# Performance work log

Measured on AMD Instinct MI355X. Metric: run time of the kernel, lower is better.

Reference implementation:

```python
import math
import jax
import jax.numpy as jnp
from jax import lax

D_MODEL = 1024
BATCH = 32
SEQ = 2048
DEPTH = 4

GRID_W = 64
CTX_LEN = 256

N_MIXERS = 3
N_A_LAYERS = (DEPTH + 2) // N_MIXERS
N_B_LAYERS = (DEPTH + 1) // N_MIXERS
N_C_LAYERS = DEPTH // N_MIXERS

BLOCK = 128
WINDOW = 128
BAND = BLOCK + 2 * WINDOW

A_HEAD_DIM = 64
A_HEADS = D_MODEL // A_HEAD_DIM
A_KV_HEADS = A_HEADS // 4
A_GROUP = A_HEADS // A_KV_HEADS
A_Q_DIM = A_HEADS * A_HEAD_DIM
A_KV_DIM = A_KV_HEADS * A_HEAD_DIM
A_QKV_DIM = A_Q_DIM + 2 * A_KV_DIM

CHUNK = 128
B_WIDTH = D_MODEL
B_GROUPS = 8
B_GROUP_W = B_WIDTH // B_GROUPS

C_HEAD_DIM = 128
C_HEADS = D_MODEL // C_HEAD_DIM
C_KV_HEADS = C_HEADS // 2
C_GROUP = C_HEADS // C_KV_HEADS
C_Q_DIM = C_HEADS * C_HEAD_DIM
C_KV_DIM = C_KV_HEADS * C_HEAD_DIM
C_QKV_DIM = C_Q_DIM + 2 * C_KV_DIM

FFN_HIDDEN = int(math.ceil(8 * D_MODEL / 3 / 256)) * 256

ROPE_THETA = 10000.0
RMS_EPS = 1e-6
LN_EPS = 1e-5
NEG_INF = -1e30


def rmsnorm(x, g):
    xf = x.astype(jnp.float32)
    y = xf * lax.rsqrt(jnp.mean(xf * xf, axis=-1, keepdims=True) + RMS_EPS)
    return (y * g.astype(jnp.float32)).astype(x.dtype)


def layernorm(x, g, b):
    xf = x.astype(jnp.float32)
    mu = jnp.mean(xf, axis=-1, keepdims=True)
    var = jnp.mean(jnp.square(xf - mu), axis=-1, keepdims=True)
    y = (xf - mu) * lax.rsqrt(var + LN_EPS)
    return (y * g.astype(jnp.float32) + b.astype(jnp.float32)).astype(x.dtype)


def modulate(h, shift, scale):
    return h * (1 + scale) + shift


def axial_rope_tables(n_tokens, head_dim):
    rows = n_tokens // GRID_W
    row_pos = jnp.repeat(jnp.arange(rows, dtype=jnp.float32), GRID_W)
    col_pos = jnp.tile(jnp.arange(GRID_W, dtype=jnp.float32), rows)
    n_freq = head_dim // 4
    inv_freq = ROPE_THETA ** (-jnp.arange(n_freq, dtype=jnp.float32) / n_freq)
    angles = jnp.concatenate([row_pos[:, None] * inv_freq, col_pos[:, None] * inv_freq], axis=-1)
    return jnp.cos(angles), jnp.sin(angles)


def apply_rope(x, cos, sin):
    xf = x.astype(jnp.float32)
    x1, x2 = jnp.split(xf, 2, axis=-1)
    c = cos[None, :, None, :]
    s = sin[None, :, None, :]
    return jnp.concatenate([x1 * c - x2 * s, x2 * c + x1 * s], axis=-1).astype(x.dtype)


def joint_softmax_attend(logit_parts, value_parts, sink=None):
    sizes = [p.shape[-1] for p in logit_parts]
    logits = jnp.concatenate([p.astype(jnp.float32) for p in logit_parts], axis=-1)
    if sink is not None:
        sink_col = jnp.broadcast_to(sink.astype(jnp.float32)[None, :, :, None, None], logits.shape[:-1] + (1,))
        logits = jnp.concatenate([logits, sink_col], axis=-1)
    probs = jax.nn.softmax(logits, axis=-1)
    out = None
    offset = 0
    for size, v in zip(sizes, value_parts):
        p = probs[..., offset:offset + size].astype(v.dtype)
        term = jnp.einsum('bhgqk,bkhd->bqhgd', p, v)
        out = term if out is None else out + term
        offset += size
    return out


def window_sink_mixer(h_lat, h_ctx, w_qkv, w_o, sink, cos, sin, ctx_out):
    bsz, n, _ = h_lat.shape
    n_ctx = h_ctx.shape[1]
    nb = n // BLOCK
    scale = A_HEAD_DIM ** -0.5
    q, k, v = jnp.split(h_lat @ w_qkv, [A_Q_DIM, A_Q_DIM + A_KV_DIM], axis=-1)
    q = apply_rope(q.reshape(bsz, n, A_HEADS, A_HEAD_DIM), cos, sin) * scale
    k = apply_rope(k.reshape(bsz, n, A_KV_HEADS, A_HEAD_DIM), cos, sin)
    v = v.reshape(bsz, n, A_KV_HEADS, A_HEAD_DIM)
    k_c, v_c = jnp.split(h_ctx @ w_qkv[:, A_Q_DIM:], 2, axis=-1)
    k_c = k_c.reshape(bsz, n_ctx, A_KV_HEADS, A_HEAD_DIM)
    v_c = v_c.reshape(bsz, n_ctx, A_KV_HEADS, A_HEAD_DIM)
    sink_g = sink.reshape(A_KV_HEADS, A_GROUP)

    qb = jnp.moveaxis(q.reshape(bsz, nb, BLOCK, A_KV_HEADS, A_GROUP, A_HEAD_DIM), 1, 0)
    pad = ((0, 0), (WINDOW, WINDOW), (0, 0), (0, 0))
    kp = jnp.pad(k, pad)
    vp = jnp.pad(v, pad)

    def attend_block(args):
        q_blk, blk = args
        start = blk * BLOCK
        k_band = lax.dynamic_slice_in_dim(kp, start, BAND, axis=1)
        v_band = lax.dynamic_slice_in_dim(vp, start, BAND, axis=1)
        qpos = start + jnp.arange(BLOCK)
        kpos = start - WINDOW + jnp.arange(BAND)
        mask = (jnp.abs(qpos[:, None] - kpos[None, :]) <= WINDOW) & (kpos[None, :] >= 0) & (kpos[None, :] < n)
        s_band = jnp.einsum('bqhgd,bkhd->bhgqk', q_blk, k_band).astype(jnp.float32)
        s_band = jnp.where(mask, s_band, NEG_INF)
        s_ctx = jnp.einsum('bqhgd,bkhd->bhgqk', q_blk, k_c)
        return joint_softmax_attend([s_band, s_ctx], [v_band, v_c], sink_g)

    o = lax.map(attend_block, (qb, jnp.arange(nb)))
    y_lat = jnp.moveaxis(o, 0, 1).reshape(bsz, n, A_Q_DIM) @ w_o
    y_ctx = None
    if ctx_out:
        q_c = (h_ctx @ w_qkv[:, :A_Q_DIM]).reshape(bsz, n_ctx, A_KV_HEADS, A_GROUP, A_HEAD_DIM) * scale
        s_cc = jnp.einsum('bqhgd,bkhd->bhgqk', q_c, k_c)
        y_ctx = joint_softmax_attend([s_cc], [v_c], sink_g).reshape(bsz, n_ctx, A_Q_DIM) @ w_o
    return y_lat, y_ctx


def chunk_gmlp(h, w_in, b_in, ln_g, ln_b, w_s, b_s, w_o):
    bsz, n, _ = h.shape
    z = jax.nn.gelu(h @ w_in + b_in, approximate=False)
    u, v = jnp.split(z, 2, axis=-1)
    v = layernorm(v, ln_g, ln_b).reshape(bsz, n // CHUNK, CHUNK, B_GROUPS, B_GROUP_W)
    mixed = jnp.einsum('gpq,bnqgc->bnpgc', w_s, v) + b_s.T[None, None, :, :, None]
    return (u * mixed.reshape(bsz, n, B_WIDTH)) @ w_o


def chunk_gmlp_mixer(h_lat, h_ctx, w_in, b_in, ln_g, ln_b, w_s, b_s, w_o, ctx_out):
    y_lat = chunk_gmlp(h_lat, w_in, b_in, ln_g, ln_b, w_s, b_s, w_o)
    y_ctx = chunk_gmlp(h_ctx, w_in, b_in, ln_g, ln_b, w_s, b_s, w_o) if ctx_out else None
    return y_lat, y_ctx


def global_qknorm_mixer(h_lat, h_ctx, w_qkv, w_o, q_g, k_g, cos, sin, ctx_out):
    bsz, n, _ = h_lat.shape
    n_ctx = h_ctx.shape[1]
    nb = n // BLOCK
    scale = C_HEAD_DIM ** -0.5
    q, k, v = jnp.split(h_lat @ w_qkv, [C_Q_DIM, C_Q_DIM + C_KV_DIM], axis=-1)
    q = apply_rope(rmsnorm(q.reshape(bsz, n, C_HEADS, C_HEAD_DIM), q_g), cos, sin) * scale
    k = apply_rope(rmsnorm(k.reshape(bsz, n, C_KV_HEADS, C_HEAD_DIM), k_g), cos, sin)
    v = v.reshape(bsz, n, C_KV_HEADS, C_HEAD_DIM)
    k_c, v_c = jnp.split(h_ctx @ w_qkv[:, C_Q_DIM:], 2, axis=-1)
    k_c = rmsnorm(k_c.reshape(bsz, n_ctx, C_KV_HEADS, C_HEAD_DIM), k_g)
    v_c = v_c.reshape(bsz, n_ctx, C_KV_HEADS, C_HEAD_DIM)

    qb = jnp.moveaxis(q.reshape(bsz, nb, BLOCK, C_KV_HEADS, C_GROUP, C_HEAD_DIM), 1, 0)

    def attend_block(q_blk):
        s_lat = jnp.einsum('bqhgd,bkhd->bhgqk', q_blk, k)
        s_ctx = jnp.einsum('bqhgd,bkhd->bhgqk', q_blk, k_c)
        return joint_softmax_attend([s_lat, s_ctx], [v, v_c])

    o = lax.map(attend_block, qb)
    y_lat = jnp.moveaxis(o, 0, 1).reshape(bsz, n, C_Q_DIM) @ w_o
    y_ctx = None
    if ctx_out:
        q_c = rmsnorm((h_ctx @ w_qkv[:, :C_Q_DIM]).reshape(bsz, n_ctx, C_HEADS, C_HEAD_DIM), q_g) * scale
        q_c = q_c.reshape(bsz, n_ctx, C_KV_HEADS, C_GROUP, C_HEAD_DIM)
        s_cc = jnp.einsum('bqhgd,bkhd->bhgqk', q_c, k_c)
        y_ctx = joint_softmax_attend([s_cc], [v_c]).reshape(bsz, n_ctx, C_Q_DIM) @ w_o
    return y_lat, y_ctx


def swiglu(h, w_in, w_out):
    gate, up = jnp.split(h @ w_in, 2, axis=-1)
    return (jax.nn.silu(gate) * up) @ w_out


def setup_inputs(seed: int = 0) -> dict:
    key = jax.random.key(seed)
    ks = jax.random.split(key, 24)

    def nrm(k, shape, scale):
        return jax.random.normal(k, shape, jnp.float32) * scale

    d = D_MODEL
    return {
        'x': nrm(ks[0], (BATCH, SEQ, d), 1.0),
        'c': nrm(ks[1], (BATCH, d), 1.0),
        'ctx': nrm(ks[2], (BATCH, CTX_LEN, d), 1.0),
        'c_ctx': nrm(ks[3], (d,), 1.0),
        'ada_w': nrm(ks[4], (DEPTH, d, 6 * d), 0.5 * d ** -0.5),
        'ada_b': nrm(ks[5], (DEPTH, 6 * d), 0.01),
        'norm_g': 1.0 + nrm(ks[6], (DEPTH, 4, d), 0.01),
        'ffn_w_in': nrm(ks[7], (DEPTH, d, 2 * FFN_HIDDEN), d ** -0.5),
        'ffn_w_out': nrm(ks[8], (DEPTH, FFN_HIDDEN, d), FFN_HIDDEN ** -0.5),
        'a_w_qkv': nrm(ks[9], (N_A_LAYERS, d, A_QKV_DIM), d ** -0.5),
        'a_w_o': nrm(ks[10], (N_A_LAYERS, A_Q_DIM, d), A_Q_DIM ** -0.5),
        'a_sink': nrm(ks[11], (N_A_LAYERS, A_HEADS), 0.5),
        'b_w_in': nrm(ks[12], (N_B_LAYERS, d, 2 * B_WIDTH), d ** -0.5),
        'b_b_in': nrm(ks[13], (N_B_LAYERS, 2 * B_WIDTH), 0.01),
        'b_ln_g': 1.0 + nrm(ks[14], (N_B_LAYERS, B_WIDTH), 0.01),
        'b_ln_b': nrm(ks[15], (N_B_LAYERS, B_WIDTH), 0.01),
        'b_w_s': nrm(ks[16], (N_B_LAYERS, B_GROUPS, CHUNK, CHUNK), CHUNK ** -0.5),
        'b_b_s': 1.0 + nrm(ks[17], (N_B_LAYERS, B_GROUPS, CHUNK), 0.02),
        'b_w_o': nrm(ks[18], (N_B_LAYERS, B_WIDTH, d), B_WIDTH ** -0.5),
        'c_w_qkv': nrm(ks[19], (N_C_LAYERS, d, C_QKV_DIM), d ** -0.5),
        'c_w_o': nrm(ks[20], (N_C_LAYERS, C_Q_DIM, d), C_Q_DIM ** -0.5),
        'c_q_g': 1.0 + nrm(ks[21], (N_C_LAYERS, C_HEAD_DIM), 0.01),
        'c_k_g': 1.0 + nrm(ks[22], (N_C_LAYERS, C_HEAD_DIM), 0.01),
    }


def reference(x, c, ctx, c_ctx, ada_w, ada_b, norm_g, ffn_w_in, ffn_w_out,
              a_w_qkv, a_w_o, a_sink,
              b_w_in, b_b_in, b_ln_g, b_ln_b, b_w_s, b_b_s, b_w_o,
              c_w_qkv, c_w_o, c_q_g, c_k_g):
    n = x.shape[1]
    cos_a, sin_a = axial_rope_tables(n, A_HEAD_DIM)
    cos_c, sin_c = axial_rope_tables(n, C_HEAD_DIM)
    silu_c = jax.nn.silu(c)
    silu_cc = jax.nn.silu(c_ctx)
    ctx_s = ctx
    for i in range(DEPTH):
        ctx_out = i < DEPTH - 1
        kind = i % N_MIXERS
        j = i // N_MIXERS
        mod_l = silu_c @ ada_w[i] + ada_b[i]
        mod_c = silu_cc @ ada_w[i] + ada_b[i]
        sh_ml, sc_ml, g_ml, sh_fl, sc_fl, g_fl = [m[:, None, :] for m in jnp.split(mod_l, 6, axis=-1)]
        sh_mc, sc_mc, g_mc, sh_fc, sc_fc, g_fc = jnp.split(mod_c, 6, axis=-1)

# ... rest of the reference not shown
```

## Files before the change

kernel.hip:

```cpp
#include <hip/hip_runtime.h>
#include <hip/hip_cooperative_groups.h>
#include <cstdio>
#include <cstdint>
namespace cg = cooperative_groups;
namespace pg8 {
#define PG8_LAS __attribute__((address_space(3)))
typedef unsigned short bf16_t;
typedef short bf16x8 __attribute__((ext_vector_type(8)));
typedef float f32x4 __attribute__((ext_vector_type(4)));
typedef unsigned u32x4 __attribute__((ext_vector_type(4)));
constexpr int BM = 256, BK = 64, HALF = 128, HTB = HALF * BK * 2  , STAGE_BYTES = 8 * HTB, NXCD = 8, WGM = 8;

__host__ __device__ __forceinline__ int lds_byte(int r, int c) { const int st = (r >> 4) * 2 + (c >> 5), rr = r & 15, cc = c & 31, ob = rr * 64 + cc * 2; return st * 1024 + (ob ^ (((ob >> 9) & 1) << 5)); }
__host__ __device__ __forceinline__ void stage_rc(int b, int& R, int& C) { const int st = b / 1024, sb = b % 1024, swz = sb ^ (((sb >> 9) & 1) << 5); R = (st >> 1) * 16 + swz / 64; C = (st & 1) * 32 + (swz % 64) / 2; }
__host__ __device__ __forceinline__ int perm32(int rho) { const int n = rho >> 4, i = rho & 15; return 8 * (i >> 2) + 4 * n + (i & 3); }

struct Unit { int pm, pn; };
struct Gemm { const bf16_t* A; const bf16_t* Bt; int M, N, K; };

struct StaticOrder {
    int nM, nN, nwg, G, c;
    __host__ __device__ void init(int M, int N, int G_, int c_) { nM = M / BM; nN = N / BM; nwg = nM * nN; G = G_; c = c_; }
    __host__ __device__ bool next(int i, Unit& u) const {
        const long L = (long)i * G + c; if (L >= nwg) return false;
// ... 331 lines not shown
#pragma unroll
        for (int j = 0; j < 4; ++j) { qf[d0][j] *= rstd * g0[j]; qf[d0][4 + j] *= rstd * g1[j]; } }
    }
    if (u.qpos0 >= 0) {
      const int pos = u.qpos0 + wid * 32 + r32;
      const float* cp = u.cosT + (long)pos * (DH / 2) + hi * 8; const float* sp = u.sinT + (long)pos * (DH / 2) + hi * 8;
#pragma unroll
      for (int d0 = 0; d0 < NB / 2; ++d0) {
        const f32x4 c0 = *(const f32x4*)(cp + d0 * 16), c1 = *(const f32x4*)(cp + d0 * 16 + 4), s0 = *(const f32x4*)(sp + d0 * 16), s1 = *(const f32x4*)(sp + d0 * 16 + 4);
#pragma unroll
        for (int j = 0; j < 8; ++j) { const float c = j < 4 ? c0[j & 3] : c1[j & 3], s = j < 4 ? s0[j & 3] : s1[j & 3];
          const float x1 = qf[d0][j], x2 = qf[d0 + NB / 2][j]; qf[d0][j] = x1 * c - x2 * s; qf[d0 + NB / 2][j] = x2 * c + x1 * s; }
      }
    }
#pragma unroll
    for (int d0 = 0; d0 < NB; ++d0) { u32x4 w = {cvtpk(qf[d0][0], qf[d0][1]), cvtpk(qf[d0][2], qf[d0][3]), cvtpk(qf[d0][4], qf[d0][5]), cvtpk(qf[d0][6], qf[d0][7])}; qr[d0] = *reinterpret_cast<bf16x8*>(&w); }
  }
  const int sr = DH == 128 ? (tid >> 4) : (tid >> 3), sc = DH == 128 ? (tid & 15) * 8 : (tid & 7) * 8;
  const int vb0 = (int)(uintptr_t)V_lds + v_rd_base(lane);
  struct { bf16x8 v[NLD], k[NLD]; } st_[SDEPTH];
  const int qp = u.qpos0 + wid * 32 + r32;
#define TROW(t) ((t) < u.nctx ? u.ctx_row0 + 64 * (t) : u.lat_row0 + u.band_kp0 + 64 * ((t) - u.nctx))
#define TKP(t) (u.band_kp0 + 64 * ((t) - u.nctx))
#define SLOAD(i, t) do { const long row_ = TROW(t); _Pragma("unroll") for (int l_ = 0; l_ < NLD; ++l_) { \
    st_[i].v[l_] = *reinterpret_cast<const bf16x8*>(u.Vc + (row_ + sr + 32 * l_) * PITCH + sc); st_[i].k[l_] = *reinterpret_cast<const bf16x8*>(u.Kc + (row_ + sr + 32 * l_) * PITCH + sc); } } while (0)
#define SWRITE(b, i) do { _Pragma("unroll") for (int l_ = 0; l_ < NLD; ++l_) { *(bf16x8*)(V_lds + (b) * TB + v_st<DH>(sr + 32 * l_, sc)) = st_[i].v[l_]; \
    *(bf16x8*)(K_lds + (b) * TB + kswz<DH>(sr + 32 * l_, sc * 2)) = st_[i].k[l_]; } } while (0)
#define SWAIT() do { if constexpr (SDEPTH == 1) asm volatile("s_waitcnt vmcnt(0)" ::: "memory"); else if constexpr (NLD == 2) asm volatile("s_waitcnt vmcnt(4)" ::: "memory"); else asm volatile("s_waitcnt vmcnt(2)" ::: "memory"); } while (0)
#define RESC(a) do { if (__any((a) < 1.f)) { if (hi == 0) al_l[r32] = (a); asm volatile("s_waitcnt lgkmcnt(0)" ::: "memory"); \
    _Pragma("unroll") for (int d = 0; d < NO; ++d) _Pragma("unroll") for (int r = 0; r < 16; ++r) o[d][r] *= al_l[crow(r, hi)]; } } while (0)
#define AMASK(P0, P1, t) do { if constexpr (MASK) { if ((t) >= u.nctx) wmask(P0, P1, TKP(t), qp, hi); } } while (0)
  f32x16 pA0, pA1, pB0, pB1; float mnA, mnB, alA, alB; bf16x8 pa0, pa1, pa2, pa3; const int NT = u.NT;
  constexpr int SE = 0, SO = SDEPTH - 1;
  SLOAD(SE, 0); asm volatile("s_waitcnt vmcnt(0)" ::: "memory"); SWRITE(0, SE); __syncthreads();
  qkt<DH>(pA0, pA1, K_lds, qr, r32, hi); AMASK(pA0, pA1, 0); partialSM<DH>(pA0, pA1, m_reg, mnA, alA);
  SLOAD(SO, 1); if constexpr (SDEPTH == 2) { if (2 < NT) SLOAD(SE, 2); }
  SWAIT(); SWRITE(1, SO); __syncthreads();
  for (int j = 1; j + 1 < NT; j += 2) {
    SBAR(); qkt<DH>(pB0, pB1, K_lds + TB, qr, r32, hi); AMASK(pB0, pB1, j);
    finishSM(pA0, pA1, alA, l_reg, pa0, pa1, pa2, pa3); SBAR();
    SLOAD(SO, j + SDEPTH); SBAR();
    pv_all<DH>(o, vb0, pa0, pa1, pa2, pa3); partialSM<DH>(pB0, pB1, m_reg, mnB, alB);
    __syncthreads(); SWAIT(); SWRITE(0, SE);
    RESC(alB); __syncthreads();
    SBAR(); qkt<DH>(pA0, pA1, K_lds, qr, r32, hi); AMASK(pA0, pA1, j + 1);
    finishSM(pB0, pB1, alB, l_reg, pa0, pa1, pa2, pa3); SBAR();
    if (SDEPTH == 1 || j + 3 < NT) SLOAD(SE, j + 1 + SDEPTH); SBAR();
    pv_all<DH>(o, vb0 + TB, pa0, pa1, pa2, pa3); partialSM<DH>(pA0, pA1, m_reg, mnA, alA);
    __syncthreads(); SWAIT(); SWRITE(1, SO);
    RESC(alA); __syncthreads();
  }
  SBAR(); qkt<DH>(pB0, pB1, K_lds + TB, qr, r32, hi); AMASK(pB0, pB1, NT - 1);
  finishSM(pA0, pA1, alA, l_reg, pa0, pa1, pa2, pa3); SBAR();
  pv_all<DH>(o, vb0, pa0, pa1, pa2, pa3); partialSM<DH>(pB0, pB1, m_reg, mnB, alB);
  __syncthreads(); RESC(alB);
  finishSM(pB0, pB1, alB, l_reg, pa0, pa1, pa2, pa3); SBAR();
  pv_all<DH>(o, vb0 + TB, pa0, pa1, pa2, pa3);
  l_reg += __builtin_amdgcn_exp2f(u.sink_l2 - m_reg * SC<DH>::C);
  if (hi == 0) li_l[r32] = l_reg; asm volatile("s_waitcnt lgkmcnt(0)" ::: "memory");
  float rli[16];
#pragma unroll
  for (int r = 0; r < 16; ++r) rli[r] = __builtin_amdgcn_rcpf(li_l[crow(r, hi)]);
  { bf16* stg = (bf16*)(lds + 4 * TB + 2048) + wid * (32 * DH);
#pragma unroll
    for (int r = 0; r < 16; ++r) { const int orow = crow(r, hi);
#pragma unroll
      for (int d0 = 0; d0 < NO; ++d0) { const float v = o[d0][r] * rli[r]; const unsigned w = cvtpk(v, v); stg[orow * DH + d0 * 32 + r32] = (bf16)(w & 0xffffu); } }
    asm volatile("s_waitcnt lgkmcnt(0)" ::: "memory");
    constexpr int CPR = DH / 8, RPI = 64 / CPR;
    bf16* Ow = u.O + (long)(wid * 32) * DM;
#pragma unroll
    for (int i = 0; i < 32 / RPI; ++i) { const int row = i * RPI + lane / CPR, ch = lane % CPR; const u32x4 v = *(const u32x4*)(stg + row * DH + ch * 8); *(u32x4*)(Ow + (long)row * DM + ch * 8) = v; } }
  __syncthreads();
#undef TROW
#undef TKP
#undef SLOAD
#undef SWRITE
#undef SWAIT
#undef RESC
#undef AMASK
}
}

__device__ __forceinline__ void transpose_item(const float* W, int K, int N, bf16* WT, int k0, int n0, int drow0, LAS float* scr, int lane) {
#pragma unroll 8
    for (int i = 0; i < 32; ++i) { const int kk = 2 * i + (lane >> 5); scr[kk * 33 + (lane & 31)] = W[(size_t)(k0 + kk) * N + n0 + (lane & 31)]; }
    asm volatile("s_waitcnt lgkmcnt(0)" ::: "memory");
    const int c = lane & 7;
#pragma unroll
    for (int j = 0; j < 4; ++j) { const int n = (lane >> 3) + 8 * j; const LAS float* s = scr + (8 * c) * 33 + n;
        u32x4 o; o.x = cvtpk(s[0 * 33], s[1 * 33]); o.y = cvtpk(s[2 * 33], s[3 * 33]); o.z = cvtpk(s[4 * 33], s[5 * 33]); o.w = cvtpk(s[6 * 33], s[7 * 33]);
        *(u32x4*)(WT + (size_t)(drow0 + n) * K + k0 + 8 * c) = o; }
    asm volatile("s_waitcnt lgkmcnt(0)" ::: "memory");
}
__device__ __forceinline__ int ffn_in_row(int n0) { return n0 < FFH ? 256 * (n0 >> 7) + (n0 & 127) : 256 * ((n0 - FFH) >> 7) + 128 + ((n0 - FFH) & 127); }

__device__ __forceinline__ void row_combine(const float* xin, const bf16* y, float* xout, bf16* h, const float* gate, const float* npost, const float* npre, const float* sh, const float* sc, int lane) {
    f32x4 xv[4];
#pragma unroll
    for (int j = 0; j < 4; ++j) xv[j] = ((const f32x4*)xin)[lane + 64 * j];
    if (y) {
        u32x2 yv[4]; float ss = 0.f;
#pragma unroll
        for (int j = 0; j < 4; ++j) { yv[j] = ((const u32x2*)y)[lane + 64 * j]; const float a = bflo(yv[j].x), b = bfhi(yv[j].x), c = bflo(yv[j].y), d = bfhi(yv[j].y); ss += (a * a + b * b) + (c * c + d * d); }
        const float rstd = rsqrtf(wave_sum(ss) * (1.0f / DM) + 1e-6f);
#pragma unroll
        for (int j = 0; j < 4; ++j) { const f32x4 g4 = ((const f32x4*)gate)[lane + 64 * j], n4 = ((const f32x4*)npost)[lane + 64 * j];
            const f32x4 yf = {bflo(yv[j].x), bfhi(yv[j].x), bflo(yv[j].y), bfhi(yv[j].y)};
            xv[j] = xv[j] + g4 * (yf * rstd * n4); }
        if (xout) {
#pragma unroll
            for (int j = 0; j < 4; ++j) ((f32x4*)xout)[lane + 64 * j] = xv[j]; }
    }
    if (h) {
        float ss = 0.f;
#pragma unroll
        for (int j = 0; j < 4; ++j) ss += (xv[j].x * xv[j].x + xv[j].y * xv[j].y) + (xv[j].z * xv[j].z + xv[j].w * xv[j].w);
        const float rstd = rsqrtf(wave_sum(ss) * (1.0f / DM) + 1e-6f);
#pragma unroll
        for (int j = 0; j < 4; ++j) { const f32x4 n4 = ((const f32x4*)npre)[lane + 64 * j], s4 = ((const f32x4*)sc)[lane + 64 * j], b4 = ((const f32x4*)sh)[lane + 64 * j];
            const f32x4 hv = (xv[j] * rstd * n4) * (s4 + 1.0f) + b4;
            u32x2 w; w.x = cvtpk(hv.x, hv.y); w.y = cvtpk(hv.z, hv.w); ((u32x2*)h)[lane + 64 * j] = w; }
    }
}

struct Args { const float* in[23]; float* out; unsigned char* ws; int ph_lo, ph_hi; };

__global__ void __launch_bounds__(512, 2) mega(Args args) {
    extern __shared__ __attribute__((aligned(16))) unsigned char lds[];
    cg::grid_group grid = cg::this_grid();
    const int tid = threadIdx.x, lane = tid & 63, wave = __builtin_amdgcn_readfirstlane(tid >> 6);
    const int G = gridDim.x, bx = blockIdx.x;
    const int vcu = (G % 8 == 0) ? (bx % 8) * (G / 8) + bx / 8 : bx;
    const int gw = vcu * 8 + wave, NGW = G * 8;
    const int lo = args.ph_lo, hi = args.ph_hi;
    unsigned char* ws = args.ws;
    const float* x_in = args.in[0]; const float* c_in = args.in[1]; const float* ctx_in = args.in[2]; const float* cctx_in = args.in[3];
    const float* ada_w = args.in[4]; const float* ada_b = args.in[5]; const float* norm_g = args.in[6];
    float* modp = (float*)(ws + OFF_MODP); float* mods = (float*)(ws + OFF_MODS);
    float* cosA = (float*)(ws + OFF_ROPE); float* sinA = cosA + 2048 * 32; float* cosC = sinA + 2048 * 32; float* sinC = cosC + 2048 * 64;
    bf16* Wsb = (bf16*)(ws + OFF_WS);
    unsigned char* Wb = ws + OFF_W;
    float* XC = (float*)(ws + OFF_XC); float* XL = args.out;
    bf16* Hb = (bf16*)(ws + OFF_H); bf16* Yb = (bf16*)(ws + OFF_Y); bf16* QKV = (bf16*)(ws + OFF_BIG); bf16* Ob = (bf16*)(ws + OFF_O); bf16* HID = (bf16*)(ws + OFF_BIG);
    int ph = 0;
#ifndef PH_MASK
#define PH_MASK 0xffff
#endif
#define RUN(p) (lo <= (p) && (p) < hi)
#define ON(b) ((PH_MASK >> (b)) & 1)
#ifndef G1MASK
#define G1MASK 7
#endif
#ifndef ATMASK
#define ATMASK 3
#endif
#define ATK(k) ((ATMASK >> (k)) & 1)
#define G1K(k) ((G1MASK >> (k)) & 1)
#define SEAM(p) do { if (RUN(p) && RUN((p) + 1)) grid.sync(); } while (0)

    if (ON(0) && RUN(ph)) {
        LAS float* scr = (LAS float*)((LAS unsigned char*)lds + wave * 16896);
        for (int it = gw; it < 96 * 8; it += NGW) {
            const int cb = it % 96, ks = it / 96, k0 = ks * 128;
            for (int idx = lane; idx < NMODROW * 128; idx += 64) { const int r = idx >> 7, kk = idx & 127; const float v = r < 32 ? c_in[r * DM + k0 + kk] : cctx_in[k0 + kk];
                scr[idx] = v / (1.0f + __expf(-v)); }
            asm volatile("s_waitcnt lgkmcnt(0)" ::: "memory");
            f32x4 acc[NMODROW];
#pragma unroll
            for (int r = 0; r < NMODROW; ++r) acc[r] = (f32x4){0.f, 0.f, 0.f, 0.f};
            const int li = cb / 24, col0 = (cb % 24) * 256 + lane * 4;
            const float* wp = ada_w + ((size_t)li * DM + k0) * MODW + col0;
#pragma unroll 2
            for (int kk = 0; kk < 128; ++kk) { const f32x4 w4 = *(const f32x4*)(wp + (size_t)kk * MODW);
#pragma unroll
                for (int r = 0; r < NMODROW; ++r) { const float s = scr[r * 128 + kk]; acc[r] = acc[r] + w4 * s; } }
#pragma unroll
            for (int r = 0; r < NMODROW; ++r) *(f32x4*)(modp + ((size_t)ks * NMODROW + r) * (4 * MODW) + li * MODW + col0) = acc[r];
            asm volatile("s_waitcnt lgkmcnt(0)" ::: "memory");
        }
        {
            constexpr int I_FI = 16 * 176, I_FO = 44 * 32, I_AQ = 16 * 48, I_AO = 16 * 32, I_BI = 16 * 64, I_BO = 16 * 32, I_CQ = 16 * 64, I_CO = 16 * 32;
            constexpr int NIT = 4 * I_FI + 4 * I_FO + 2 * I_AQ + 2 * I_AO + I_BI + I_BO + I_CQ + I_CO;
            for (int it = NGW - 1 - gw; it < NIT; it += NGW) {
                int r = it;
                if (r < 4 * I_FI) { const int l = r / I_FI; r %= I_FI; const int kb = r / 176, nb = r % 176;
                    transpose_item(args.in[7] + (size_t)l * DM * 2 * FFH, DM, 2 * FFH, (bf16*)(Wb + W_FI) + (size_t)l * 2 * FFH * DM, kb * 64, nb * 32, ffn_in_row(nb * 32), scr, lane); continue; } r -= 4 * I_FI;
                if (r < 4 * I_FO) { const int l = r / I_FO; r %= I_FO; const int kb = r / 32, nb = r % 32;
                    transpose_item(args.in[8] + (size_t)l * FFH * DM, FFH, DM, (bf16*)(Wb + W_FO) + (size_t)l * DM * FFH, kb * 64, nb * 32, nb * 32, scr, lane); continue; } r -= 4 * I_FO;
                if (r < 2 * I_AQ) { const int l = r / I_AQ; r %= I_AQ; const int kb = r / 48, nb = r % 48;
                    transpose_item(args.in[9] + (size_t)l * DM * 1536, DM, 1536, (bf16*)(Wb + W_AQ) + (size_t)l * 1536 * DM, kb * 64, nb * 32, nb * 32, scr, lane); continue; } r -= 2 * I_AQ;
                if (r < 2 * I_AO) { const int l = r / I_AO; r %= I_AO; const int kb = r / 32, nb = r % 32;
                    transpose_item(args.in[10] + (size_t)l * DM * DM, DM, DM, (bf16*)(Wb + W_AO) + (size_t)l * DM * DM, kb * 64, nb * 32, nb * 32, scr, lane); continue; } r -= 2 * I_AO;
                if (r < I_BI) { const int kb = r / 64, nb = r % 64; transpose_item(args.in[12], DM, 2048, (bf16*)(Wb + W_BI), kb * 64, nb * 32, nb * 32, scr, lane); continue; } r -= I_BI;
                if (r < I_BO) { const int kb = r / 32, nb = r % 32; transpose_item(args.in[18], DM, DM, (bf16*)(Wb + W_BO), kb * 64, nb * 32, nb * 32, scr, lane); continue; } r -= I_BO;
                if (r < I_CQ) { const int kb = r / 64, nb = r % 64; transpose_item(args.in[19], DM, 2048, (bf16*)(Wb + W_CQ), kb * 64, nb * 32, nb * 32, scr, lane); continue; } r -= I_CQ;
                { const int kb = r / 32, nb = r % 32; transpose_item(args.in[20], DM, DM, (bf16*)(Wb + W_CO), kb * 64, nb * 32, nb * 32, scr, lane); }
            }
        }
        {
            const int gt = gw * 64 + lane, NGT = NGW * 64;
            const float* wsf = args.in[16];
            for (int e = gt; e < 8 * 128 * 128 / 2; e += NGT) ((unsigned*)Wsb)[e] = cvtpk(wsf[2 * e], wsf[2 * e + 1]);
            for (int e = gt; e < 2048 * 32; e += NGT) { const int t = e >> 5, p = e & 31, j = p & 15; const float pos = (float)(p < 16 ? (t >> 6) : (t & 63));
                const float inv = exp2f(-(float)j * (13.287712379549449f / 16.0f)); const float a = pos * inv; cosA[e] = cosf(a); sinA[e] = sinf(a); }
            for (int e = gt; e < 2048 * 64; e += NGT) { const int t = e >> 6, p = e & 63, j = p & 31; const float pos = (float)(p < 32 ? (t >> 6) : (t & 63));
                const float inv = exp2f(-(float)j * (13.287712379549449f / 32.0f)); const float a = pos * inv; cosC[e] = cosf(a); sinC[e] = sinf(a); }
        }
    }
    SEAM(ph); ++ph;
    if (ON(1) && RUN(ph)) {
        const int gt = gw * 64 + lane, NGT = NGW * 64;
        for (int e = gt; e < DEPTH * NMODROW * MODW / 4; e += NGT) {
            const int c4 = e % (MODW / 4), rr = (e / (MODW / 4)) % NMODROW, li = e / (MODW / 4 * NMODROW);
            f32x4 s = *(const f32x4*)(ada_b + li * MODW + c4 * 4);
#pragma unroll
            for (int k = 0; k < 8; ++k) s = s + *(const f32x4*)(modp + ((size_t)k * NMODROW + rr) * (4 * MODW) + li * MODW + c4 * 4);
            *(f32x4*)(mods + ((size_t)li * NMODROW + rr) * MODW + c4 * 4) = s;
        }
    }
    SEAM(ph); ++ph;
    if (ON(2) && RUN(ph)) {
        for (int m = gw; m < MTOT; m += NGW) {
            const int r = m < MLAT ? (m >> 11) : 32; const float* md = mods + (size_t)r * MODW;
            const float* xin = m < MLAT ? x_in + (size_t)m * DM : ctx_in + (size_t)(m - MLAT) * DM;
            row_combine(xin, nullptr, nullptr, Hb + (size_t)m * DM, nullptr, nullptr, norm_g, md, md + DM, lane);
        }
    }
    SEAM(ph); ++ph;

    for (int step = 3; step < 3 + 8 * DEPTH; ++step, ++ph) {
        const int li = (step - 3) >> 3, op = (step - 3) & 7;
        int tid = threadIdx.x; asm volatile("" : "+v"(tid));
        const int lane = tid & 63, wave = __builtin_amdgcn_readfirstlane(tid >> 6), gw = vcu * 8 + wave;
        const int kind = li % 3; const int ja = li / 3; const bool ctx_out = li < DEPTH - 1; const int Mact = ctx_out ? MTOT : MLAT;
        const float* ng = norm_g + (size_t)li * 4 * DM;
        const bool noop = (op == 1 && kind == 1);
        if (RUN(ph) && !noop) {
            if (ON(3) && ((op == 0 && kind != 1) || op == 3 || op == 6)) {
                pg8::Gemm g; pg8::EpiBf16<0> E; E.bias = nullptr; E.split_cols = 0; E.split_stride = 0; E.scale0 = 1.f;
                if (op == 0) { const int N1 = kind == 0 ? 1536 : 2048; g.A = Hb; g.Bt = kind == 0 ? (const bf16*)(Wb + W_AQ) + (size_t)ja * 1536 * DM : (const bf16*)(Wb + W_CQ); g.M = MTOT; g.N = N1; g.K = DM; E.O = QKV; E.ldc = N1; }
                else if (op == 3) { g.A = Ob; g.Bt = kind == 0 ? (const bf16*)(Wb + W_AO) + (size_t)ja * DM * DM : kind == 1 ? (const bf16*)(Wb + W_BO) : (const bf16*)(Wb + W_CO); g.M = Mact; g.N = DM; g.K = DM; E.O = Yb; E.ldc = DM; }
                else { g.A = HID; g.Bt = (const bf16*)(Wb + W_FO) + (size_t)li * DM * FFH; g.M = Mact; g.N = DM; g.K = FFH; E.O = Yb; E.ldc = DM; }
                pg8::StaticOrder S; S.init(g.M, g.N, G, bx);
                pg8::gemm_phase<pg8::EpiBf16<0>, pg8::StaticOrder, true, true>((PG8_LAS unsigned char*)lds, g, S, E);
            }
            else if (ON(4) && op == 0) {
                pg8::Gemm g{Hb, (const bf16*)(Wb + W_BI), MTOT, 2048, DM}; pg8::StaticOrder S; S.init(MTOT, 2048, G, bx);
                pg8::EpiBf16<1> E{QKV, 2048, args.in[13], 0, 0, 1.f}; pg8::gemm_phase<pg8::EpiBf16<1>, pg8::StaticOrder, true, true>((PG8_LAS unsigned char*)lds, g, S, E);
            }
            else if (ON(5) && op == 5) {
                pg8::Gemm g{Hb, (const bf16*)(Wb + W_FI) + (size_t)li * 2 * FFH * DM, Mact, 2 * FFH, DM}; pg8::StaticOrder S; S.init(Mact, 2 * FFH, G, bx);
                pg8::EpiSwiglu E{HID, FFH}; pg8::gemm_phase<pg8::EpiSwiglu, pg8::StaticOrder, true, true>((PG8_LAS unsigned char*)lds, g, S, E);
            }
            else if (ON(6) && op == 1) {
                if (kind == 0) {
                    for (int m = gw; m < MLAT; m += NGW) { const int t = m & 2047; bf16* kp = QKV + (size_t)m * 1536 + 1024 + (lane >> 4) * 64 + (lane & 15) * 2;
                        const unsigned w1 = *(const unsigned*)kp, w2 = *(const unsigned*)(kp + 32);
                        const f32x2 c = *(const f32x2*)(cosA + t * 32 + (lane & 15) * 2), s = *(const f32x2*)(sinA + t * 32 + (lane & 15) * 2);
                        const float a0 = bflo(w1), a1 = bfhi(w1), b0 = bflo(w2), b1 = bfhi(w2);
                        *(unsigned*)kp = cvtpk(a0 * c.x - b0 * s.x, a1 * c.y - b1 * s.y); *(unsigned*)(kp + 32) = cvtpk(b0 * c.x + a0 * s.x, b1 * c.y + a1 * s.y); }
                } else {
                    const float* kg = args.in[22];
                    for (int m = gw; m < MTOT; m += NGW) { bf16* kp = QKV + (size_t)m * 2048 + 1024 + (lane >> 4) * 128 + (lane & 15) * 4; const int i0 = (lane & 15) * 4;
// ... 63 lines not shown
                        float s = 0.f;
#pragma unroll
                        for (int j = 0; j < 16; ++j) s += f[j];
                        const float mean = wave_sum(s) * (1.0f / 1024.0f); float q = 0.f;
#pragma unroll
                        for (int j = 0; j < 16; ++j) { const float dd = f[j] - mean; q += dd * dd; }
                        const float rstd = rsqrtf(wave_sum(q) * (1.0f / 1024.0f) + 1e-5f);
                        if (lane == 0) stat[wave * 16 + rr] = (f32x2){mean, rstd}; }
                    __syncthreads();
                    for (int gi = 0; gi < 4; ++gi) {
                        const int g = gh * 4 + gi;
                        const f32x4 lg0 = *(const f32x4*)(lng + g * 128 + sc), lg1 = *(const f32x4*)(lng + g * 128 + sc + 4), lb0 = *(const f32x4*)(lnb + g * 128 + sc), lb1 = *(const f32x4*)(lnb + g * 128 + sc + 4);
#pragma unroll
                        for (int l = 0; l < 4; ++l) { const int rl = sr + 32 * l; const bf16x8 raw = *(const bf16x8*)(QKV + (row0 + rl) * 2048 + 1024 + g * 128 + sc);
                            const f32x2 st = stat[rl]; float f[8];
#pragma unroll
                            for (int j = 0; j < 8; ++j) f[j] = (bf2f(raw[j]) - st.x) * st.y * (j < 4 ? lg0[j & 3] : lg1[j & 3]) + (j < 4 ? lb0[j & 3] : lb1[j & 3]);
                            u32x4 w = {cvtpk(f[0], f[1]), cvtpk(f[2], f[3]), cvtpk(f[4], f[5]), cvtpk(f[6], f[7])};
                            *(u32x4*)(V_lds + (l >> 1) * TB + att::v_st<128>(sr + 32 * (l & 1), sc)) = w; }
                        bf16x8 pa[2][4];
#pragma unroll
                        for (int T = 0; T < 2; ++T)
#pragma unroll
                            for (int ks = 0; ks < 4; ++ks) pa[T][ks] = *(const bf16x8*)(Wsb + (size_t)g * 16384 + (32 * rb + r32) * 128 + 64 * T + 16 * ks + 8 * hh);
                        __syncthreads();
                        f32x16 o[2]; o[0] = f32x16{}; o[1] = f32x16{};
                        if (chh == 0) {
                            att::pv_one<128, 0>(o[0], vb0, pa[0][0], pa[0][1], pa[0][2], pa[0][3]); att::pv_one<128, 1>(o[1], vb0, pa[0][0], pa[0][1], pa[0][2], pa[0][3]);
                            att::pv_one<128, 0>(o[0], vb0 + TB, pa[1][0], pa[1][1], pa[1][2], pa[1][3]); att::pv_one<128, 1>(o[1], vb0 + TB, pa[1][0], pa[1][1], pa[1][2], pa[1][3]);
                        } else {
                            att::pv_one<128, 2>(o[0], vb0, pa[0][0], pa[0][1], pa[0][2], pa[0][3]); att::pv_one<128, 3>(o[1], vb0, pa[0][0], pa[0][1], pa[0][2], pa[0][3]);
                            att::pv_one<128, 2>(o[0], vb0 + TB, pa[1][0], pa[1][1], pa[1][2], pa[1][3]); att::pv_one<128, 3>(o[1], vb0 + TB, pa[1][0], pa[1][1], pa[1][2], pa[1][3]);
                        }
#pragma unroll
                        for (int r = 0; r < 16; ++r) { const int p = 32 * rb + att::crow(r, hh); const float bias = bsb[g * 128 + p];
#pragma unroll
                            for (int d = 0; d < 2; ++d) { const int col = g * 128 + 32 * (2 * chh + d) + r32;
                                const float uu = bf2f((short)QKV[(row0 + p) * 2048 + col]); const float v = uu * (o[d][r] + bias);
                                Ob[(row0 + p) * DM + col] = (bf16)(cvtpk(v, v) & 0xffffu); } }
                        __syncthreads();
                    }
                }

            }
            else if (ON(9) && op == 4) {
                for (int m = gw; m < Mact; m += NGW) {
                    const int r = m < MLAT ? (m >> 11) : 32; const float* md = mods + ((size_t)li * NMODROW + r) * MODW;
                    const float* xin = m < MLAT ? (li == 0 ? x_in : XL) + (size_t)m * DM : (li == 0 ? ctx_in : XC) + (size_t)(m - MLAT) * DM;
                    float* xout = m < MLAT ? XL + (size_t)m * DM : XC + (size_t)(m - MLAT) * DM;
                    row_combine(xin, Yb + (size_t)m * DM, xout, Hb + (size_t)m * DM, md + 2 * DM, ng + DM, ng + 2 * DM, md + 3 * DM, md + 4 * DM, lane);
                }
            }
            else if (ON(10) && op == 7) {
                const bool last = li == DEPTH - 1;
                for (int m = gw; m < Mact; m += NGW) {
                    const int r = m < MLAT ? (m >> 11) : 32; const float* md = mods + ((size_t)li * NMODROW + r) * MODW; const float* mdn = md + (size_t)NMODROW * MODW;
                    float* xio = m < MLAT ? XL + (size_t)m * DM : XC + (size_t)(m - MLAT) * DM;
                    row_combine(xio, Yb + (size_t)m * DM, xio, last ? nullptr : Hb + (size_t)m * DM, md + 5 * DM, ng + 3 * DM, ng + 4 * DM, mdn, mdn + DM, lane);
                }
            }
        }
        if (!noop && step + 1 < 3 + 8 * DEPTH) { if (RUN(ph) && RUN(ph + 1)) grid.sync(); }
    }
#undef RUN
#undef SEAM
}

#ifndef MK_MULTI
#define MK_MULTI 0
#endif
extern "C" void kernel_launch(void* const* d_in, const int* in_sizes, int n_in, void* d_out, int out_size, void* d_ws, size_t ws_size, hipStream_t stream) {
    static int grid = 0;
    if (grid == 0) {
        if (n_in != 23 || ws_size < WS_END) { fprintf(stderr, "kernel_launch: unexpected n_in %d / ws_size %zu (need %zu)\n", n_in, ws_size, (size_t)WS_END); grid = -1; return; }
        int dev = 0, cus = 0, per_cu = 0;
        hipGetDevice(&dev); hipDeviceGetAttribute(&cus, hipDeviceAttributeMultiprocessorCount, dev);
        if (hipFuncSetAttribute((const void*)mega, hipFuncAttributeMaxDynamicSharedMemorySize, LDS_BYTES) != hipSuccess) { fprintf(stderr, "kernel_launch: hipFuncSetAttribute failed\n"); grid = -1; return; }
        if (hipOccupancyMaxActiveBlocksPerMultiprocessor(&per_cu, (const void*)mega, 512, LDS_BYTES) != hipSuccess || per_cu < 1) { fprintf(stderr, "kernel_launch: occupancy query says %d\n", per_cu); per_cu = 1; }
        (void)hipGetLastError();
        grid = cus * per_cu;
        fprintf(stderr, "kernel_launch: grid %d (cus %d x %d)\n", grid, cus, per_cu);
    }
    if (grid < 0) return;
    Args a{};
    for (int i = 0; i < 23; ++i) a.in[i] = (const float*)d_in[i];
    a.out = (float*)d_out; a.ws = (unsigned char*)d_ws;
#if MK_MULTI
    const int nph = 3 + 8 * DEPTH;
    for (int p = 0; p < nph; ++p) { a.ph_lo = p; a.ph_hi = p + 1; hipLaunchKernelGGL(mega, dim3(grid), dim3(512), LDS_BYTES, stream, a); }
#else
    a.ph_lo = 0; a.ph_hi = 1000;
    void* params[] = {&a};
    hipError_t e = hipLaunchCooperativeKernel((const void*)mega, dim3(grid), dim3(512), params, LDS_BYTES, stream);
    if (e != hipSuccess) fprintf(stderr, "kernel_launch: cooperative launch failed: %s (grid %d)\n", hipGetErrorString(e), grid);
#endif
// ... 2 lines not shown
```

Measured before the change: 10.61 ms.

## Skip out-of-window attention tiles, batch row combines, vectorize gMLP epilogue

Windowed attention now checks per wave whether each 64-key tile overlaps the query band and skips the QK, softmax and PV work for tiles that cannot contribute. Row-combine steps handle two rows per wave so more loads are in flight. The gMLP gating epilogue is staged through LDS so global reads and writes become 16-byte vector accesses. The weight transpose loads all values into registers before writing LDS. Debug repetition macros (NPRO, REP_MASK) are also added, and they are inactive by default.

```diff
diff --git a/kernel.hip b/kernel.hip
--- a/kernel.hip
+++ b/kernel.hip
@@ -387,30 +387,40 @@
 #define AMASK(P0, P1, t) do { if constexpr (MASK) { if ((t) >= u.nctx) wmask(P0, P1, TKP(t), qp, hi); } } while (0)
   f32x16 pA0, pA1, pB0, pB1; float mnA, mnB, alA, alB; bf16x8 pa0, pa1, pa2, pa3; const int NT = u.NT;
   constexpr int SE = 0, SO = SDEPTH - 1;
+  const int qw = __builtin_amdgcn_readfirstlane(u.qpos0 + wid * 32);
+#define ACT(t) (!MASK || (t) < u.nctx || (TKP(t) <= qw + 159 && TKP(t) + 63 >= qw - 128))
+  bool actA = true, actB = true;
   SLOAD(SE, 0); asm volatile("s_waitcnt vmcnt(0)" ::: "memory"); SWRITE(0, SE); __syncthreads();
   qkt<DH>(pA0, pA1, K_lds, qr, r32, hi); AMASK(pA0, pA1, 0); partialSM<DH>(pA0, pA1, m_reg, mnA, alA);
   SLOAD(SO, 1); if constexpr (SDEPTH == 2) { if (2 < NT) SLOAD(SE, 2); }
   SWAIT(); SWRITE(1, SO); __syncthreads();
   for (int j = 1; j + 1 < NT; j += 2) {
-    SBAR(); qkt<DH>(pB0, pB1, K_lds + TB, qr, r32, hi); AMASK(pB0, pB1, j);
-    finishSM(pA0, pA1, alA, l_reg, pa0, pa1, pa2, pa3); SBAR();
+    actB = ACT(j);
+    SBAR(); if (actB) { qkt<DH>(pB0, pB1, K_lds + TB, qr, r32, hi); AMASK(pB0, pB1, j); }
+    if (actA) finishSM(pA0, pA1, alA, l_reg, pa0, pa1, pa2, pa3); SBAR();
     SLOAD(SO, j + SDEPTH); SBAR();
-    pv_all<DH>(o, vb0, pa0, pa1, pa2, pa3); partialSM<DH>(pB0, pB1, m_reg, mnB, alB);
+    if (actA) pv_all<DH>(o, vb0, pa0, pa1, pa2, pa3);
+    if (actB) partialSM<DH>(pB0, pB1, m_reg, mnB, alB); else alB = 1.f;
     __syncthreads(); SWAIT(); SWRITE(0, SE);
     RESC(alB); __syncthreads();
-    SBAR(); qkt<DH>(pA0, pA1, K_lds, qr, r32, hi); AMASK(pA0, pA1, j + 1);
-    finishSM(pB0, pB1, alB, l_reg, pa0, pa1, pa2, pa3); SBAR();
+    actA = ACT(j + 1);
+    SBAR(); if (actA) { qkt<DH>(pA0, pA1, K_lds, qr, r32, hi); AMASK(pA0, pA1, j + 1); }
+    if (actB) finishSM(pB0, pB1, alB, l_reg, pa0, pa1, pa2, pa3); SBAR();
     if (SDEPTH == 1 || j + 3 < NT) SLOAD(SE, j + 1 + SDEPTH); SBAR();
-    pv_all<DH>(o, vb0 + TB, pa0, pa1, pa2, pa3); partialSM<DH>(pA0, pA1, m_reg, mnA, alA);
+    if (actB) pv_all<DH>(o, vb0 + TB, pa0, pa1, pa2, pa3);
+    if (actA) partialSM<DH>(pA0, pA1, m_reg, mnA, alA); else alA = 1.f;
     __syncthreads(); SWAIT(); SWRITE(1, SO);
     RESC(alA); __syncthreads();
   }
-  SBAR(); qkt<DH>(pB0, pB1, K_lds + TB, qr, r32, hi); AMASK(pB0, pB1, NT - 1);
-  finishSM(pA0, pA1, alA, l_reg, pa0, pa1, pa2, pa3); SBAR();
-  pv_all<DH>(o, vb0, pa0, pa1, pa2, pa3); partialSM<DH>(pB0, pB1, m_reg, mnB, alB);
+  actB = ACT(NT - 1);
+  SBAR(); if (actB) { qkt<DH>(pB0, pB1, K_lds + TB, qr, r32, hi); AMASK(pB0, pB1, NT - 1); }
+  if (actA) finishSM(pA0, pA1, alA, l_reg, pa0, pa1, pa2, pa3); SBAR();
+  if (actA) pv_all<DH>(o, vb0, pa0, pa1, pa2, pa3);
+  if (actB) partialSM<DH>(pB0, pB1, m_reg, mnB, alB); else alB = 1.f;
   __syncthreads(); RESC(alB);
-  finishSM(pB0, pB1, alB, l_reg, pa0, pa1, pa2, pa3); SBAR();
-  pv_all<DH>(o, vb0 + TB, pa0, pa1, pa2, pa3);
+  if (actB) { finishSM(pB0, pB1, alB, l_reg, pa0, pa1, pa2, pa3); SBAR();
+    pv_all<DH>(o, vb0 + TB, pa0, pa1, pa2, pa3); }
+#undef ACT
   l_reg += __builtin_amdgcn_exp2f(u.sink_l2 - m_reg * SC<DH>::C);
   if (hi == 0) li_l[r32] = l_reg; asm volatile("s_waitcnt lgkmcnt(0)" ::: "memory");
   float rli[16];
@@ -438,8 +448,11 @@
 }
 
 __device__ __forceinline__ void transpose_item(const float* W, int K, int N, bf16* WT, int k0, int n0, int drow0, LAS float* scr, int lane) {
-#pragma unroll 8
-    for (int i = 0; i < 32; ++i) { const int kk = 2 * i + (lane >> 5); scr[kk * 33 + (lane & 31)] = W[(size_t)(k0 + kk) * N + n0 + (lane & 31)]; }
+    float tv[32];
+#pragma unroll
+    for (int i = 0; i < 32; ++i) tv[i] = W[(size_t)(k0 + 2 * i + (lane >> 5)) * N + n0 + (lane & 31)];
+#pragma unroll
+    for (int i = 0; i < 32; ++i) scr[(2 * i + (lane >> 5)) * 33 + (lane & 31)] = tv[i];
     asm volatile("s_waitcnt lgkmcnt(0)" ::: "memory");
     const int c = lane & 7;
 #pragma unroll
@@ -450,32 +463,42 @@
 }
 __device__ __forceinline__ int ffn_in_row(int n0) { return n0 < FFH ? 256 * (n0 >> 7) + (n0 & 127) : 256 * ((n0 - FFH) >> 7) + 128 + ((n0 - FFH) & 127); }
 
-__device__ __forceinline__ void row_combine(const float* xin, const bf16* y, float* xout, bf16* h, const float* gate, const float* npost, const float* npre, const float* sh, const float* sc, int lane) {
-    f32x4 xv[4];
-#pragma unroll
-    for (int j = 0; j < 4; ++j) xv[j] = ((const f32x4*)xin)[lane + 64 * j];
-    if (y) {
-        u32x2 yv[4]; float ss = 0.f;
-#pragma unroll
-        for (int j = 0; j < 4; ++j) { yv[j] = ((const u32x2*)y)[lane + 64 * j]; const float a = bflo(yv[j].x), b = bfhi(yv[j].x), c = bflo(yv[j].y), d = bfhi(yv[j].y); ss += (a * a + b * b) + (c * c + d * d); }
-        const float rstd = rsqrtf(wave_sum(ss) * (1.0f / DM) + 1e-6f);
-#pragma unroll
-        for (int j = 0; j < 4; ++j) { const f32x4 g4 = ((const f32x4*)gate)[lane + 64 * j], n4 = ((const f32x4*)npost)[lane + 64 * j];
-            const f32x4 yf = {bflo(yv[j].x), bfhi(yv[j].x), bflo(yv[j].y), bfhi(yv[j].y)};
-            xv[j] = xv[j] + g4 * (yf * rstd * n4); }
-        if (xout) {
-#pragma unroll
-            for (int j = 0; j < 4; ++j) ((f32x4*)xout)[lane + 64 * j] = xv[j]; }
-    }
-    if (h) {
-        float ss = 0.f;
-#pragma unroll
-        for (int j = 0; j < 4; ++j) ss += (xv[j].x * xv[j].x + xv[j].y * xv[j].y) + (xv[j].z * xv[j].z + xv[j].w * xv[j].w);
-        const float rstd = rsqrtf(wave_sum(ss) * (1.0f / DM) + 1e-6f);
-#pragma unroll
-        for (int j = 0; j < 4; ++j) { const f32x4 n4 = ((const f32x4*)npre)[lane + 64 * j], s4 = ((const f32x4*)sc)[lane + 64 * j], b4 = ((const f32x4*)sh)[lane + 64 * j];
-            const f32x4 hv = (xv[j] * rstd * n4) * (s4 + 1.0f) + b4;
-            u32x2 w; w.x = cvtpk(hv.x, hv.y); w.y = cvtpk(hv.z, hv.w); ((u32x2*)h)[lane + 64 * j] = w; }
+struct RowJob { const float* xin; const bf16* y; float* xout; bf16* h; const float* gate; const float* sh; const float* sc; };
+template <int NR, bool HASY, bool HASH>
+__device__ __forceinline__ void combine_rows(const RowJob (&J)[NR], const float* npost, const float* npre, int lane, float gmul) {
+    f32x4 xv[NR][4]; u32x2 yv[NR][4];
+#pragma unroll
+    for (int q = 0; q < NR; ++q)
+#pragma unroll
+        for (int j = 0; j < 4; ++j) { xv[q][j] = ((const f32x4*)J[q].xin)[lane + 64 * j]; if constexpr (HASY) yv[q][j] = ((const u32x2*)J[q].y)[lane + 64 * j]; }
+    if constexpr (HASY) {
+        float rstd[NR];
+#pragma unroll
+        for (int q = 0; q < NR; ++q) { float ss = 0.f;
+#pragma unroll
+            for (int j = 0; j < 4; ++j) { const float a = bflo(yv[q][j].x), b = bfhi(yv[q][j].x), c = bflo(yv[q][j].y), d = bfhi(yv[q][j].y); ss += (a * a + b * b) + (c * c + d * d); }
+            rstd[q] = rsqrtf(wave_sum(ss) * (1.0f / DM) + 1e-6f) * gmul; }
+#pragma unroll
+        for (int j = 0; j < 4; ++j) { const f32x4 n4 = ((const f32x4*)npost)[lane + 64 * j];
+#pragma unroll
+            for (int q = 0; q < NR; ++q) { const f32x4 g4 = ((const f32x4*)J[q].gate)[lane + 64 * j];
+                const f32x4 yf = {bflo(yv[q][j].x), bfhi(yv[q][j].x), bflo(yv[q][j].y), bfhi(yv[q][j].y)};
+                xv[q][j] = xv[q][j] + g4 * (yf * rstd[q] * n4);
+                ((f32x4*)J[q].xout)[lane + 64 * j] = xv[q][j]; } }
+    }
+    if constexpr (HASH) {
+        float rstd[NR];
+#pragma unroll
+        for (int q = 0; q < NR; ++q) { float ss = 0.f;
+#pragma unroll
+            for (int j = 0; j < 4; ++j) ss += (xv[q][j].x * xv[q][j].x + xv[q][j].y * xv[q][j].y) + (xv[q][j].z * xv[q][j].z + xv[q][j].w * xv[q][j].w);
+            rstd[q] = rsqrtf(wave_sum(ss) * (1.0f / DM) + 1e-6f); }
+#pragma unroll
+        for (int j = 0; j < 4; ++j) { const f32x4 n4 = ((const f32x4*)npre)[lane + 64 * j];
+#pragma unroll
+            for (int q = 0; q < NR; ++q) { const f32x4 s4 = ((const f32x4*)J[q].sc)[lane + 64 * j], b4 = ((const f32x4*)J[q].sh)[lane + 64 * j];
+                const f32x4 hv = (xv[q][j] * rstd[q] * n4) * (s4 + 1.0f) + b4;
+                u32x2 w; w.x = cvtpk(hv.x, hv.y); w.y = cvtpk(hv.z, hv.w); ((u32x2*)J[q].h)[lane + 64 * j] = w; } }
     }
 }
 
@@ -484,10 +507,9 @@
 __global__ void __launch_bounds__(512, 2) mega(Args args) {
     extern __shared__ __attribute__((aligned(16))) unsigned char lds[];
     cg::grid_group grid = cg::this_grid();
-    const int tid = threadIdx.x, lane = tid & 63, wave = __builtin_amdgcn_readfirstlane(tid >> 6);
     const int G = gridDim.x, bx = blockIdx.x;
     const int vcu = (G % 8 == 0) ? (bx % 8) * (G / 8) + bx / 8 : bx;
-    const int gw = vcu * 8 + wave, NGW = G * 8;
+    const int NGW = G * 8;
     const int lo = args.ph_lo, hi = args.ph_hi;
     unsigned char* ws = args.ws;
     const float* x_in = args.in[0]; const float* c_in = args.in[1]; const float* ctx_in = args.in[2]; const float* cctx_in = args.in[3];
@@ -514,6 +536,13 @@
 #define G1K(k) ((G1MASK >> (k)) & 1)
 #define SEAM(p) do { if (RUN(p) && RUN((p) + 1)) grid.sync(); } while (0)
 
+#ifndef NPRO
+#define NPRO 1
+#endif
+    for (int prep = 0; prep < NPRO; ++prep) {
+    if (prep) { grid.sync(); ph -= 3; }
+    int tid = threadIdx.x; asm volatile("" : "+v"(tid));
+    const int lane = tid & 63, wave = __builtin_amdgcn_readfirstlane(tid >> 6), gw = vcu * 8 + wave;
     if (ON(0) && RUN(ph)) {
         LAS float* scr = (LAS float*)((LAS unsigned char*)lds + wave * 16896);
         for (int it = gw; it < 96 * 8; it += NGW) {
@@ -576,15 +605,19 @@
     }
     SEAM(ph); ++ph;
     if (ON(2) && RUN(ph)) {
-        for (int m = gw; m < MTOT; m += NGW) {
-            const int r = m < MLAT ? (m >> 11) : 32; const float* md = mods + (size_t)r * MODW;
-            const float* xin = m < MLAT ? x_in + (size_t)m * DM : ctx_in + (size_t)(m - MLAT) * DM;
-            row_combine(xin, nullptr, nullptr, Hb + (size_t)m * DM, nullptr, nullptr, norm_g, md, md + DM, lane);
+        for (int m0 = gw; m0 < MTOT; m0 += 2 * NGW) {
+            RowJob J[2];
+#pragma unroll
+            for (int q = 0; q < 2; ++q) { int m = m0 + q * NGW; if (m >= MTOT) m = m0;
+                const int r = m < MLAT ? (m >> 11) : 32; const float* md = mods + (size_t)r * MODW;
+                J[q].xin = m < MLAT ? x_in + (size_t)m * DM : ctx_in + (size_t)(m - MLAT) * DM; J[q].y = nullptr; J[q].xout = nullptr; J[q].h = Hb + (size_t)m * DM; J[q].gate = nullptr; J[q].sh = md; J[q].sc = md + DM; }
+            combine_rows<2, false, true>(J, nullptr, norm_g, lane, 1.0f);
         }
     }
     SEAM(ph); ++ph;
-
-    for (int step = 3; step < 3 + 8 * DEPTH; ++step, ++ph) {
+    }
+
+    for (int step = 3, rep = 0; step < 3 + 8 * DEPTH; ) {
         const int li = (step - 3) >> 3, op = (step - 3) & 7;
         int tid = threadIdx.x; asm volatile("" : "+v"(tid));
         const int lane = tid & 63, wave = __builtin_amdgcn_readfirstlane(tid >> 6), gw = vcu * 8 + wave;
@@ -714,35 +747,57 @@
                             att::pv_one<128, 2>(o[0], vb0, pa[0][0], pa[0][1], pa[0][2], pa[0][3]); att::pv_one<128, 3>(o[1], vb0, pa[0][0], pa[0][1], pa[0][2], pa[0][3]);
                             att::pv_one<128, 2>(o[0], vb0 + TB, pa[1][0], pa[1][1], pa[1][2], pa[1][3]); att::pv_one<128, 3>(o[1], vb0 + TB, pa[1][0], pa[1][1], pa[1][2], pa[1][3]);
                         }
-#pragma unroll
-                        for (int r = 0; r < 16; ++r) { const int p = 32 * rb + att::crow(r, hh); const float bias = bsb[g * 128 + p];
-#pragma unroll
-                            for (int d = 0; d < 2; ++d) { const int col = g * 128 + 32 * (2 * chh + d) + r32;
-                                const float uu = bf2f((short)QKV[(row0 + p) * 2048 + col]); const float v = uu * (o[d][r] + bias);
-                                Ob[(row0 + p) * DM + col] = (bf16)(cvtpk(v, v) & 0xffffu); } }
+                        { bf16* stg = (bf16*)((char*)lds + 2 * TB + 1024) + wave * 2048;
+#pragma unroll
+                          for (int r = 0; r < 16; ++r) { const int pr = att::crow(r, hh); const float bias = bsb[g * 128 + 32 * rb + pr];
+#pragma unroll
+                            for (int d = 0; d < 2; ++d) { const float v = o[d][r] + bias; stg[pr * 64 + d * 32 + r32] = (bf16)(cvtpk(v, v) & 0xffffu); } }
+                          asm volatile("s_waitcnt lgkmcnt(0)" ::: "memory");
+#pragma unroll
+                          for (int i = 0; i < 4; ++i) { const int row = i * 8 + (lane >> 3), ch = lane & 7; const bf16x8 mv = *(const bf16x8*)(stg + row * 64 + ch * 8);
+                            const size_t gr = row0 + 32 * rb + row; const int col = g * 128 + 64 * chh + ch * 8;
+                            const bf16x8 uv = *(const bf16x8*)(QKV + gr * 2048 + col); float f[8];
+#pragma unroll
+                            for (int e = 0; e < 8; ++e) f[e] = bf2f(uv[e]) * bf2f(mv[e]);
+                            u32x4 w = {cvtpk(f[0], f[1]), cvtpk(f[2], f[3]), cvtpk(f[4], f[5]), cvtpk(f[6], f[7])};
+                            *(u32x4*)(Ob + gr * DM + col) = w; } }
                         __syncthreads();
                     }
                 }
 
             }
             else if (ON(9) && op == 4) {
-                for (int m = gw; m < Mact; m += NGW) {
-                    const int r = m < MLAT ? (m >> 11) : 32; const float* md = mods + ((size_t)li * NMODROW + r) * MODW;
-                    const float* xin = m < MLAT ? (li == 0 ? x_in : XL) + (size_t)m * DM : (li == 0 ? ctx_in : XC) + (size_t)(m - MLAT) * DM;
-                    float* xout = m < MLAT ? XL + (size_t)m * DM : XC + (size_t)(m - MLAT) * DM;
-                    row_combine(xin, Yb + (size_t)m * DM, xout, Hb + (size_t)m * DM, md + 2 * DM, ng + DM, ng + 2 * DM, md + 3 * DM, md + 4 * DM, lane);
+                for (int m0 = gw; m0 < Mact; m0 += 2 * NGW) {
+                    RowJob J[2];
+#pragma unroll
+                    for (int q = 0; q < 2; ++q) { int m = m0 + q * NGW; if (m >= Mact) m = m0;
+                        const int r = m < MLAT ? (m >> 11) : 32; const float* md = mods + ((size_t)li * NMODROW + r) * MODW;
+                        J[q].xin = m < MLAT ? (li == 0 ? x_in : XL) + (size_t)m * DM : (li == 0 ? ctx_in : XC) + (size_t)(m - MLAT) * DM;
+                        J[q].xout = m < MLAT ? XL + (size_t)m * DM : XC + (size_t)(m - MLAT) * DM;
+                        J[q].y = Yb + (size_t)m * DM; J[q].h = Hb + (size_t)m * DM; J[q].gate = md + 2 * DM; J[q].sh = md + 3 * DM; J[q].sc = md + 4 * DM; }
+                    combine_rows<2, true, true>(J, ng + DM, ng + 2 * DM, lane, 1.0f);
                 }
             }
             else if (ON(10) && op == 7) {
                 const bool last = li == DEPTH - 1;
-                for (int m = gw; m < Mact; m += NGW) {
-                    const int r = m < MLAT ? (m >> 11) : 32; const float* md = mods + ((size_t)li * NMODROW + r) * MODW; const float* mdn = md + (size_t)NMODROW * MODW;
-                    float* xio = m < MLAT ? XL + (size_t)m * DM : XC + (size_t)(m - MLAT) * DM;
-                    row_combine(xio, Yb + (size_t)m * DM, xio, last ? nullptr : Hb + (size_t)m * DM, md + 5 * DM, ng + 3 * DM, ng + 4 * DM, mdn, mdn + DM, lane);
+                for (int m0 = gw; m0 < Mact; m0 += 2 * NGW) {
+                    RowJob J[2];
+#pragma unroll
+                    for (int q = 0; q < 2; ++q) { int m = m0 + q * NGW; if (m >= Mact) m = m0;
+                        const int r = m < MLAT ? (m >> 11) : 32; const float* md = mods + ((size_t)li * NMODROW + r) * MODW; const float* mdn = md + (size_t)NMODROW * MODW;
+                        float* xio = m < MLAT ? XL + (size_t)m * DM : XC + (size_t)(m - MLAT) * DM;
+                        J[q].xin = xio; J[q].xout = xio; J[q].y = Yb + (size_t)m * DM; J[q].h = Hb + (size_t)m * DM; J[q].gate = md + 5 * DM; J[q].sh = mdn; J[q].sc = mdn + DM; }
+                    if (last) combine_rows<2, true, false>(J, ng + 3 * DM, nullptr, lane, 1.0f);
+                    else combine_rows<2, true, true>(J, ng + 3 * DM, ng + 4 * DM, lane, 1.0f);
                 }
             }
         }
         if (!noop && step + 1 < 3 + 8 * DEPTH) { if (RUN(ph) && RUN(ph + 1)) grid.sync(); }
+#ifdef REP_MASK
+        if (((REP_MASK >> (step - 3)) & 1) && rep == 0) { rep = 1; continue; }
+        rep = 0;
+#endif
+        ++step; ++ph;
     }
 #undef RUN
 #undef SEAM
```

Result: faster. 10.25 ms (-3.4%).
